# Kernel optimization log

Hardware: AMD Instinct MI355X
Metric: run time of the kernel (lower is better)

## Reference

```python
import jax, jax.numpy as jnp
from jax import lax
import numpy as np

D_MODEL = 4096
BATCH = 2
SEQ = 4096
DEPTH = 1

CTX_LEN = 256
GRID_W = 64
HG_HEADS = 16
HG_DIM = 128
HG_WIDTH = HG_HEADS * HG_DIM
RET_HEADS = 16
RET_DK = 128
RET_DV = 128
RET_QK_WIDTH = RET_HEADS * RET_DK
RET_V_WIDTH = RET_HEADS * RET_DV
RET_DECAY_EXP_MIN = 5.0
RET_DECAY_EXP_MAX = 12.0
D_FF = 4 * D_MODEL
CHUNK = 64
ROPE_BASE = 10000.0
EPS = 1e-6
ADALN_SCALE = 0.3
STATE_SPLITS = (HG_WIDTH, HG_WIDTH, HG_WIDTH, RET_QK_WIDTH, RET_V_WIDTH)
READ_SPLITS = (HG_WIDTH, HG_WIDTH, RET_QK_WIDTH, RET_V_WIDTH, D_MODEL, D_MODEL)
N_STATE_COLS = sum(STATE_SPLITS)
N_IN_COLS = N_STATE_COLS + sum(READ_SPLITS)


F32 = jnp.float32


def _rmsnorm(x, gain):
    xf = x.astype(F32)
    y = xf * lax.rsqrt(jnp.mean(xf * xf, axis=-1, keepdims=True) + EPS)
    return (y * gain.astype(F32)).astype(x.dtype)


def _head_rmsnorm(o, gain):
    return o * lax.rsqrt(jnp.mean(o * o, axis=-1, keepdims=True) + EPS) * gain.astype(F32)


def _head_layernorm(o):
    mu = jnp.mean(o, axis=-1, keepdims=True)
    oc = o - mu
    return oc * lax.rsqrt(jnp.mean(oc * oc, axis=-1, keepdims=True) + EPS)


def _split_cols(a, sizes):
    out, off = [], 0
    for s in sizes:
        out.append(a[..., off:off + s])
        off += s
    return out


def _split_heads(a, n_heads):
    b, t, w = a.shape
    return a.reshape(b, t, n_heads, w // n_heads).transpose(0, 2, 1, 3)


def _merge_heads(a):
    b, h, t, d = a.shape
    return a.transpose(0, 2, 1, 3).reshape(b, t, h * d)


def _flip(a):
    return None if a is None else jnp.flip(a, axis=2)


def _rope_2d(t_len):
    rows = t_len // GRID_W
    pos = jnp.arange(rows * GRID_W)
    row = (pos // GRID_W).astype(F32)
    col = (pos % GRID_W).astype(F32)
    n_freq = RET_DK // 4
    inv_freq = ROPE_BASE ** (-jnp.arange(n_freq, dtype=F32) / n_freq)
    ang = jnp.concatenate([row[:, None] * inv_freq, col[:, None] * inv_freq], axis=-1)
    return jnp.cos(ang), jnp.sin(ang)


def _apply_rope(a, cos, sin):
    a1, a2 = a[..., 0::2], a[..., 1::2]
    return jnp.stack([a1 * cos - a2 * sin, a1 * sin + a2 * cos], axis=-1).reshape(a.shape)


def _chunk_scan(q, k, v, log_f, s0):
    b, h, t, _ = k.shape
    n = t // CHUNK

    def to_chunks(a):
        return jnp.moveaxis(a.astype(F32).reshape(b, h, n, CHUNK, a.shape[-1]), 2, 0)

    kc, vc, fc = to_chunks(k), to_chunks(v), to_chunks(log_f)

    def update(state, ki, vi, cum):
        last = cum[..., -1:, :]
        k_dec = ki * jnp.exp(last - cum)
        return jnp.exp(last[..., 0, :])[..., None] * state + jnp.einsum('bhck,bhcv->bhkv', k_dec, vi)

    if q is None:
        def step_state(state, inp):
            ki, vi, fi = inp
            return update(state, ki, vi, jnp.cumsum(fi, axis=-2)), None
        s_final, _ = lax.scan(step_state, s0, (kc, vc, fc))
        return None, s_final

    qc = to_chunks(q)
    mask = jnp.tril(jnp.ones((CHUNK, CHUNK), dtype=bool))[:, :, None]

    def step(state, inp):
        qi, ki, vi, fi = inp
        cum = jnp.cumsum(fi, axis=-2)
        diff = jnp.where(mask, cum[..., :, None, :] - cum[..., None, :, :], -jnp.inf)
        decay = jnp.exp(diff)
        if fi.shape[-1] == 1:
            scores = jnp.einsum('bhtk,bhsk->bhts', qi, ki) * decay[..., 0]
        else:
            scores = jnp.einsum('bhtk,bhsk,bhtsk->bhts', qi, ki, decay)
        o = (jnp.einsum('bhck,bhkv->bhcv', qi * jnp.exp(cum), state)
             + jnp.einsum('bhts,bhsv->bhtv', scores, vi))
        return update(state, ki, vi, cum), o

    s_final, oc = lax.scan(step, s0, (qc, kc, vc, fc))
    return jnp.moveaxis(oc, 0, 2).reshape(b, h, t, -1), s_final


def _prefix_bidirectional_scan(q_ctx, k_ctx, v_ctx, lf_ctx, q_lat, k_lat, v_lat, lf_lat):
    b, h, _, dk = k_lat[0].shape
    dv = v_lat.shape[-1]
    zero = jnp.zeros((b, h, dk, dv), F32)
    oc_f, sc_f = _chunk_scan(q_ctx, k_ctx[0], v_ctx, lf_ctx[0], zero)
    oc_b, sc_b = _chunk_scan(_flip(q_ctx), _flip(k_ctx[1]), _flip(v_ctx), _flip(lf_ctx[1]), zero)
    ox_f, _ = _chunk_scan(q_lat, k_lat[0], v_lat, lf_lat[0], sc_f)
    ox_b, _ = _chunk_scan(_flip(q_lat), _flip(k_lat[1]), _flip(v_lat), _flip(lf_lat[1]), sc_b)
    o_ctx = None if q_ctx is None else oc_f + _flip(oc_b)
    return o_ctx, ox_f + _flip(ox_b)


def _state_inputs(p, lb, ret_log_decay, rope):
    hg_i, hg_f_fwd, hg_f_bwd, ret_k, ret_v = _split_cols(p, STATE_SPLITS)
    b, t, _ = p.shape

    def hgrn_gates(z, lbd):
        f = lbd + (1.0 - lbd) * jax.nn.sigmoid(z.astype(F32))
        return _split_heads(1.0 - f, HG_HEADS), _split_heads(jnp.log(f), HG_HEADS)

    k_f, lf_f = hgrn_gates(hg_f_fwd, lb[0])
    k_b, lf_b = hgrn_gates(hg_f_bwd, lb[1])
    rk = _split_heads(ret_k.astype(F32), RET_HEADS) * RET_DK ** -0.5
    if rope is not None:
        rk = _apply_rope(rk, *rope)
    rlf = [jnp.broadcast_to(ret_log_decay[d][None, :, None, None], (b, RET_HEADS, t, 1)) for d in range(2)]
    return dict(hg_i=_split_heads(hg_i, HG_HEADS), hg_k=(k_f, k_b), hg_lf=(lf_f, lf_b),
                ret_k=(rk, rk), ret_v=_split_heads(ret_v, RET_HEADS), ret_lf=(rlf[0], rlf[1]))


def _read_inputs(p, rope):
    hg_q, hg_g, ret_q, ret_g, gate_hgrn, gate_ret = _split_cols(p, READ_SPLITS)
    q_h = _split_heads(jax.nn.silu(hg_q.astype(F32)) * HG_DIM ** -0.5, HG_HEADS)
    q_r = _split_heads(ret_q.astype(F32), RET_HEADS)
    if rope is not None:
        q_r = _apply_rope(q_r, *rope)
    return dict(hg_q=q_h, hg_g=hg_g, ret_q=q_r, ret_g=ret_g, gate_hgrn=gate_hgrn, gate_ret=gate_ret)


def _mixer_output(hg_o, ret_o, rd, hg_gain, w_bh, w_br, w_o, dtype):
    y_hg = _merge_heads(_head_rmsnorm(hg_o, hg_gain)).astype(dtype) * jax.nn.silu(rd['hg_g'])
    y_ret = _merge_heads(_head_layernorm(ret_o)).astype(dtype) * jax.nn.silu(rd['ret_g'])
    merged = (jax.nn.sigmoid(rd['gate_hgrn']) * (y_hg @ w_bh)
              + jax.nn.sigmoid(rd['gate_ret']) * (y_ret @ w_br))
    return merged @ w_o


def _sq_relu_mlp(h, w1, w2):
    return jnp.square(jax.nn.relu(h @ w1)) @ w2


def setup_inputs(seed: int = 0) -> dict:
    key = jax.random.key(seed)
    ks = jax.random.split(key, 18)

    def nrm(k, shape, scale):
        return jax.random.normal(k, shape, F32) * scale

    e = np.linspace(RET_DECAY_EXP_MIN, RET_DECAY_EXP_MAX, RET_HEADS).astype(np.float32)
    base_logit = jnp.asarray(np.log(np.exp2(e) - 1.0).astype(np.float32))
    return {
        "x": nrm(ks[0], (BATCH, SEQ, D_MODEL), 1.0),
        "c": nrm(ks[1], (BATCH, D_MODEL), 1.0),
        "ctx": nrm(ks[2], (BATCH, CTX_LEN, D_MODEL), 1.0),
        "c_ctx": nrm(ks[3], (D_MODEL,), 1.0),
        "w_mod": nrm(ks[4], (DEPTH, D_MODEL, 6 * D_MODEL), ADALN_SCALE * D_MODEL ** -0.5),
        "b_mod": nrm(ks[5], (DEPTH, 6 * D_MODEL), 0.02),
        "norm1_g": 1.0 + nrm(ks[6], (DEPTH, D_MODEL), 0.02),
        "norm2_g": 1.0 + nrm(ks[7], (DEPTH, D_MODEL), 0.02),
        "w_in": nrm(ks[8], (DEPTH, D_MODEL, N_IN_COLS), D_MODEL ** -0.5),
        "hg_lb_logits": nrm(ks[9], (DEPTH + 1, 2, HG_WIDTH), 0.1),
        "hg_norm_g": 1.0 + nrm(ks[10], (DEPTH, HG_DIM), 0.02),
        "ret_decay_logit": base_logit + nrm(ks[11], (DEPTH, 2, RET_HEADS), 0.1),
        "w_branch_hgrn": nrm(ks[12], (DEPTH, HG_WIDTH, D_MODEL), HG_WIDTH ** -0.5),
        "w_branch_ret": nrm(ks[13], (DEPTH, RET_V_WIDTH, D_MODEL), RET_V_WIDTH ** -0.5),
        "w_out": nrm(ks[14], (DEPTH, D_MODEL, D_MODEL), D_MODEL ** -0.5),
        "w_ff1": nrm(ks[15], (DEPTH, D_MODEL, D_FF), D_MODEL ** -0.5),
        "w_ff2": nrm(ks[16], (DEPTH, D_FF, D_MODEL), D_FF ** -0.5),
        "final_norm_g": 1.0 + nrm(ks[17], (D_MODEL,), 0.02),
    }


def reference(x, c, ctx, c_ctx, w_mod, b_mod, norm1_g, norm2_g, w_in, hg_lb_logits, hg_norm_g,
              ret_decay_logit, w_branch_hgrn, w_branch_ret, w_out, w_ff1, w_ff2, final_norm_g):
    rope = _rope_2d(x.shape[1])
    lower_bounds = jnp.cumsum(jax.nn.softmax(hg_lb_logits.astype(F32), axis=0), axis=0)[:DEPTH]
    ret_log_decay = jax.nn.log_sigmoid(ret_decay_logit.astype(F32))
    silu_c = jax.nn.silu(c)
    silu_cc = jax.nn.silu(c_ctx)

    for layer in range(DEPTH):
        keep_ctx = layer + 1 < DEPTH
        mod_x = (silu_c @ w_mod[layer] + b_mod[layer])[:, None, :]
        mod_c = silu_cc @ w_mod[layer] + b_mod[layer]
        shift1_x, scale1_x, gate1_x, shift2_x, scale2_x, gate2_x = jnp.split(mod_x, 6, axis=-1)
        shift1_c, scale1_c, gate1_c, shift2_c, scale2_c, gate2_c = jnp.split(mod_c, 6, axis=-1)

        h_x = _rmsnorm(x, norm1_g[layer]) * (1.0 + scale1_x) + shift1_x
        h_c = _rmsnorm(ctx, norm1_g[layer]) * (1.0 + scale1_c) + shift1_c
        p_x = h_x @ w_in[layer]
        p_c = h_c @ (w_in[layer] if keep_ctx else w_in[layer][:, :N_STATE_COLS])
        st_x = _state_inputs(p_x[..., :N_STATE_COLS], lower_bounds[layer], ret_log_decay[layer], rope)
        st_c = _state_inputs(p_c[..., :N_STATE_COLS], lower_bounds[layer], ret_log_decay[layer], None)
        rd_x = _read_inputs(p_x[..., N_STATE_COLS:], rope)
        rd_c = _read_inputs(p_c[..., N_STATE_COLS:], None) if keep_ctx else None

        hg_ctx, hg_lat = _prefix_bidirectional_scan(
            None if rd_c is None else rd_c['hg_q'], st_c['hg_k'], st_c['hg_i'], st_c['hg_lf'],
            rd_x['hg_q'], st_x['hg_k'], st_x['hg_i'], st_x['hg_lf'])
        ret_ctx, ret_lat = _prefix_bidirectional_scan(
            None if rd_c is None else rd_c['ret_q'], st_c['ret_k'], st_c['ret_v'], st_c['ret_lf'],
            rd_x['ret_q'], st_x['ret_k'], st_x['ret_v'], st_x['ret_lf'])

        out_x = _mixer_output(hg_lat, ret_lat, rd_x, hg_norm_g[layer], w_branch_hgrn[layer],
                              w_branch_ret[layer], w_out[layer], x.dtype)
        x = x + gate1_x * out_x
        h2_x = _rmsnorm(x, norm2_g[layer]) * (1.0 + scale2_x) + shift2_x
        x = x + gate2_x * _sq_relu_mlp(h2_x, w_ff1[layer], w_ff2[layer])

        if keep_ctx:
            out_c = _mixer_output(hg_ctx, ret_ctx, rd_c, hg_norm_g[layer], w_branch_hgrn[layer],
                                  w_branch_ret[layer], w_out[layer], ctx.dtype)
            ctx = ctx + gate1_c * out_c
            h2_c = _rmsnorm(ctx, norm2_g[layer]) * (1.0 + scale2_c) + shift2_c
            ctx = ctx + gate2_c * _sq_relu_mlp(h2_c, w_ff1[layer], w_ff2[layer])

    return _rmsnorm(x, final_norm_g)
```

## Files before the change

### kernel.hip

```cpp
#include <hip/hip_runtime.h>
#include <cstdio>
#include <cstdint>

namespace pg8 {
#define PG8_LAS __attribute__((address_space(3)))
typedef unsigned short bf16_t;
typedef short bf16x8 __attribute__((ext_vector_type(8)));
typedef float f32x4 __attribute__((ext_vector_type(4)));
typedef unsigned u32x4 __attribute__((ext_vector_type(4)));
constexpr int BM = 256, BK = 64, HALF = 128, HTB = HALF * BK * 2  , STAGE_BYTES = 8 * HTB, NXCD = 8, WGM = 8;

__host__ __device__ __forceinline__ int lds_byte(int r, int c) { const int st = (r >> 4) * 2 + (c >> 5), rr = r & 15, cc = c & 31, ob = rr * 64 + cc * 2; return st * 1024 + (ob ^ (((ob >> 9) & 1) << 5)); }
__host__ __device__ __forceinline__ void stage_rc(int b, int& R, int& C) { const int st = b / 1024, sb = b % 1024, swz = sb ^ (((sb >> 9) & 1) << 5); R = (st >> 1) * 16 + swz / 64; C = (st & 1) * 32 + (swz % 64) / 2; }
__host__ __device__ __forceinline__ int perm32(int rho) { const int n = rho >> 4, i = rho & 15; return 8 * (i >> 2) + 4 * n + (i & 3); }

struct Unit { int pm, pn, am, bn, kind; };
struct Gemm { const bf16_t* A; const bf16_t* Bt; int K; };

struct StaticOrder {
    int nM, nN, nwg, G, c;
    __host__ __device__ void init(int M, int N, int G_, int c_) { nM = M / BM; nN = N / BM; nwg = nM * nN; G = G_; c = c_; }
    __host__ __device__ bool tile(long L, Unit& u) const {
        if (L >= nwg) return false;
        int wgid = (int)L; { const int q = nwg / NXCD, r = nwg % NXCD, xcd = wgid % NXCD, off = wgid / NXCD; wgid = (xcd < r ? xcd * (q + 1) : r * (q + 1) + (xcd - r) * q) + off; }
        const int nig = WGM * nN, gid = wgid / nig, fm = gid * WGM, gsz = (nM - fm) < WGM ? (nM - fm) : WGM;
        u.pm = fm + ((wgid % nig) % gsz); u.pn = (wgid % nig) / gsz; u.am = u.pm; u.bn = u.pn; u.kind = 0; return true;
    }
    __host__ __device__ bool next(int i, Unit& u) const { return tile((long)i * G + c, u); }
};

typedef __bf16 bf16x2_t __attribute__((ext_vector_type(2)));
typedef float f32x2_t __attribute__((ext_vector_type(2)));
__device__ __forceinline__ unsigned cvt_pk_bf16(float lo, float hi) { const f32x2_t f = {lo, hi}; return __builtin_bit_cast(unsigned, __builtin_convertvector(f, bf16x2_t)); }

template <class Epi, class Sched, bool ALIGN_EPI = true>
__device__ __forceinline__ void gemm_phase(PG8_LAS unsigned char* lds, const Gemm g, const Sched& S, const Epi& E) {
    const int tid = threadIdx.x, wid = __builtin_amdgcn_readfirstlane(tid >> 6), lane = tid & 63, wr = wid >> 2, wc = wid & 3, fr = lane & 15, fq = lane >> 4;
    const int K = g.K, nt = K / BK;
    unsigned voffA[2], voffB[2];
#pragma unroll
    for (int i = 0; i < 2; ++i) { int R, C; stage_rc(tid * 16 + i * 8192, R, C); const int Rb = Epi::PERM ? ((R & ~31) + perm32(R & 31)) : R;
        voffA[i] = (unsigned)(R * K + C) * 2u; voffB[i] = (unsigned)(Rb * K + C) * 2u; }
    const size_t kstep = (size_t)(BK * 2);
    const size_t hstep = (size_t)HALF * K * 2;
    const size_t tstep = 2 * hstep;
    const unsigned ldsw = (unsigned)wid * 1024u;
    const int aoff = lds_byte(wr * 64 + fr, fq * 8), boff = lds_byte(wc * 32 + fr, fq * 8);
#define PG8_SA(b, h) (((b) * 2 + (h)) * HTB)
#define PG8_SB(b, h) ((4 + (b) * 2 + (h)) * HTB)
#define PG8_STAGE(bufoff, gbase, voff) do { _Pragma("unroll") for (int _i = 0; _i < 2; ++_i) \
        __builtin_amdgcn_global_load_lds((const unsigned*)((const char*)(gbase) + (voff)[_i]), (PG8_LAS unsigned*)(lds + (bufoff) + ldsw + _i * 8192), 16, 0, 0); } while (0)
#define PG8_LDA(dst, b, h) do { _Pragma("unroll") for (int m = 0; m < 4; ++m) _Pragma("unroll") for (int k = 0; k < 2; ++k) dst[m][k] = *(const PG8_LAS bf16x8*)(lds + PG8_SA(b, h) + aoff + m * 2048 + k * 1024); } while (0)
#define PG8_LDB(dst, b, h) do { _Pragma("unroll") for (int n = 0; n < 2; ++n) _Pragma("unroll") for (int k = 0; k < 2; ++k) dst[n][k] = *(const PG8_LAS bf16x8*)(lds + PG8_SB(b, h) + boff + n * 2048 + k * 1024); } while (0)
#define PG8_MMA(ai, bj, At, Bt) do { __builtin_amdgcn_s_setprio(1); _Pragma("unroll") for (int m = 0; m < 4; ++m) _Pragma("unroll") for (int n = 0; n < 2; ++n) _Pragma("unroll") for (int k = 0; k < 2; ++k) \
        acc[ai][bj][m][n] = __builtin_amdgcn_mfma_f32_16x16x32_bf16(Bt[n][k], At[m][k], acc[ai][bj][m][n], 0, 0, 0); __builtin_amdgcn_s_setprio(0); } while (0)
#define PG8_WAIT_V(n) asm volatile("s_waitcnt vmcnt(" #n ")" ::: "memory")
#define PG8_WAIT_L(n) asm volatile("s_waitcnt lgkmcnt(" #n ")" ::: "memory")
#define PG8_BAR __builtin_amdgcn_s_barrier()
#define PG8_SCHED __builtin_amdgcn_sched_barrier(0)
    Unit cur, nxt; int ui = 0;
    if (!S.next(0, cur)) return;
    f32x4 acc[2][2][4][2];
#pragma unroll
    for (int a = 0; a < 2; ++a)
#pragma unroll
        for (int b = 0; b < 2; ++b)
#pragma unroll
            for (int m = 0; m < 4; ++m)
#pragma unroll
                for (int n = 0; n < 2; ++n) acc[a][b][m][n] = (f32x4){0.f, 0.f, 0.f, 0.f};
    bf16x8 At[4][2], B0[2][2], B1[2][2];
    const char* cA = (const char*)g.A + (size_t)cur.am * tstep; const char* cB = (const char*)g.Bt + (size_t)cur.bn * tstep;
    PG8_STAGE(PG8_SB(0, 0), cB, voffB); PG8_STAGE(PG8_SB(0, 1), cB + hstep, voffB); PG8_STAGE(PG8_SA(0, 0), cA, voffA); PG8_STAGE(PG8_SA(0, 1), cA + hstep, voffA);
    if (wr == 1) PG8_BAR;
    PG8_WAIT_V(2); PG8_BAR;
    PG8_STAGE(PG8_SB(1, 0), cB + kstep, voffB); PG8_STAGE(PG8_SA(1, 0), cA + kstep, voffA); PG8_STAGE(PG8_SB(1, 1), cB + hstep + kstep, voffB);
    PG8_WAIT_V(6); PG8_BAR;
    for (;;) {
        const bool has_next = S.next(ui + 1, nxt);
        const char* nA = has_next ? (const char*)g.A + (size_t)nxt.am * tstep : cA; const char* nB = has_next ? (const char*)g.Bt + (size_t)nxt.bn * tstep : cB;
        for (int t = 0; t < nt; t += 2) {
            const bool last = (t == nt - 2);
            const char* a1 = cA + (size_t)(t + 1) * kstep;
            const char* a2 = last ? nA : cA + (size_t)(t + 2) * kstep; const char* b2 = last ? nB : cB + (size_t)(t + 2) * kstep;
            const char* a3 = a2 + kstep; const char* b3 = b2 + kstep;
            PG8_LDB(B0, 0, 0); PG8_LDB(B1, 0, 1); PG8_SCHED; PG8_LDA(At, 0, 0); PG8_STAGE(PG8_SA(1, 1), a1 + hstep, voffA);
            PG8_WAIT_V(8); PG8_WAIT_L(0); PG8_BAR; PG8_MMA(0, 0, At, B0); PG8_MMA(0, 1, At, B1); PG8_BAR; PG8_SCHED;
            PG8_LDA(At, 0, 1); PG8_STAGE(PG8_SB(0, 0), b2, voffB); PG8_STAGE(PG8_SB(0, 1), b2 + hstep, voffB); PG8_STAGE(PG8_SA(0, 0), a2, voffA);
            PG8_WAIT_V(8); PG8_WAIT_L(0); PG8_BAR; PG8_MMA(1, 0, At, B0); PG8_MMA(1, 1, At, B1); PG8_BAR; PG8_SCHED;
            PG8_LDB(B0, 1, 0); PG8_LDB(B1, 1, 1); PG8_SCHED; PG8_LDA(At, 1, 0); PG8_STAGE(PG8_SA(0, 1), a2 + hstep, voffA);
            PG8_WAIT_V(8); PG8_WAIT_L(0); PG8_BAR; PG8_MMA(0, 0, At, B0); PG8_MMA(0, 1, At, B1); PG8_BAR; PG8_SCHED;
            PG8_LDA(At, 1, 1); PG8_STAGE(PG8_SB(1, 0), b3, voffB); PG8_STAGE(PG8_SB(1, 1), b3 + hstep, voffB); PG8_STAGE(PG8_SA(1, 0), a3, voffA);
            PG8_WAIT_V(8); PG8_WAIT_L(0); PG8_BAR; PG8_MMA(1, 0, At, B0); PG8_MMA(1, 1, At, B1); PG8_BAR; PG8_SCHED;
        }
        if constexpr (ALIGN_EPI) { if (wr == 0) PG8_BAR; }
        const bool reset = E(acc, cur, wr, wc, fr, fq);
        if (!has_next) break;
        if (reset) {
#pragma unroll
            for (int a = 0; a < 2; ++a)
#pragma unroll
                for (int b = 0; b < 2; ++b)
#pragma unroll
                    for (int m = 0; m < 4; ++m)
#pragma unroll
                        for (int n = 0; n < 2; ++n) acc[a][b][m][n] = (f32x4){0.f, 0.f, 0.f, 0.f};
        }
        cur = nxt; cA = nA; cB = nB; ++ui;
        if constexpr (ALIGN_EPI) { if (wr == 1) PG8_BAR; }
    }
    PG8_WAIT_V(0);
    if constexpr (!ALIGN_EPI) { if (wr == 0) PG8_BAR; }
    PG8_BAR;
#undef PG8_SA
#undef PG8_SB
#undef PG8_STAGE
#undef PG8_LDA
#undef PG8_LDB
#undef PG8_MMA
#undef PG8_WAIT_V
#undef PG8_WAIT_L
#undef PG8_BAR
#undef PG8_SCHED
}
}

constexpr int NWAVES = 8;
constexpr int D = 4096, NB = 2, T = 4096, M = NB * T, CT = 256, MC = NB * CT, MA = M + MC;
constexpr int NH = 16, HD = 128, HW = NH * HD, NIN = 26624, NSTATE = 10240, DFF = 16384, NMOD = 6 * D;
// ... 159 lines not shown
    const int gt = blockIdx.x * 512 + F.tid, GT = F.G * 512;
    { float* LB = (float*)(ws + WS_LB); const float* lg = in[9];
      for (int i = gt; i < 2 * HW; i += GT) { const float l0 = lg[i], l1 = lg[2 * HW + i]; LB[i] = 1.f / (1.f + expf(l1 - l0)); } }
    if (gt < 2 * NH) ((float*)(ws + WS_LAM))[gt] = -log1pf(expf(-in[11][gt]));
    { float* COS = (float*)(ws + WS_COS); float* SIN = (float*)(ws + WS_SIN);
      for (int i = gt; i < T * 64; i += GT) { const int t = i >> 6, j = i & 63, fi = j & 31; const int pos = (j < 32) ? (t >> 6) : (t & 63);
          const float inv = powf(10000.0f, -(float)fi / 32.0f); const float ang = (float)pos * inv; float s, c; sincosf(ang, &s, &c); COS[i] = c; SIN[i] = s; } }
    {
        LAS float* sv = (LAS float*)(F.lds);
        LAS float* red = (LAS float*)(F.lds + 49152);
        for (int i = F.tid; i < 3 * D; i += 512) { const int v = i / D, k = i % D; const float x = (v < 2) ? in[1][v * D + k] : in[3][k]; sv[i] = x / (1.0f + expf(-x)); }
        __syncthreads();
        float* MOD = (float*)(ws + WS_MOD);
        for (int item = blockIdx.x; item < NMOD / 96; item += F.G) {
            const int ks = F.tid / 24, cg = F.tid % 24;
            if (F.tid < 504) {
                f32x4 a0 = {0.f, 0.f, 0.f, 0.f}, a1 = a0, a2 = a0;
                const float* wp = in[4] + 96 * item + 4 * cg;
#pragma unroll 8
                for (int k = ks; k < D; k += 21) { const f32x4 w = *(const GAS f32x4*)(wp + (size_t)k * NMOD); a0 += w * sv[k]; a1 += w * sv[D + k]; a2 += w * sv[2 * D + k]; }
#pragma unroll
                for (int j = 0; j < 4; ++j) { red[(ks * 3 + 0) * 96 + 4 * cg + j] = a0[j]; red[(ks * 3 + 1) * 96 + 4 * cg + j] = a1[j]; red[(ks * 3 + 2) * 96 + 4 * cg + j] = a2[j]; }
            }
            __syncthreads();
            if (F.tid < 288) { const int v = F.tid / 96, n = F.tid % 96; float s = 0.f;
                for (int q = 0; q < 21; ++q) s += red[(q * 3 + v) * 96 + n];
                MOD[v * NMOD + 96 * item + n] = s + in[5][96 * item + n]; }
            __syncthreads();
        }
    }
    {
        LAS float* scr = (LAS float*)(F.lds + F.wave * 16384);
        const int gw = blockIdx.x * NWAVES + F.wave, NGW = F.G * NWAVES;
        constexpr int I_IN = (D / 64) * (NIN / 32), I_BR = (HW / 64) * (D / 32), I_O = (D / 64) * (D / 32), I_1 = (D / 64) * (DFF / 32), I_2 = (DFF / 64) * (D / 32);
        constexpr int NITEMS = I_IN + 2 * I_BR + I_O + I_1 + I_2;
        bf16* WIN = (bf16*)(ws + WS_WIN); bf16* WBR = (bf16*)(ws + WS_WBR); bf16* WO = (bf16*)(ws + WS_WO); bf16* WF1 = (bf16*)(ws + WS_WF1); bf16* WF2 = (bf16*)(ws + WS_WF2);
        for (int it = gw; it < NITEMS; it += NGW) {
            int r = it;
            if (r < I_IN) { p0_transpose_item(in[8], NIN, WIN, D, 0, scr, r, F.lane); continue; } r -= I_IN;
            if (r < I_BR) { p0_transpose_item(in[12], D, WBR, HW, 0, scr, r, F.lane); continue; } r -= I_BR;
            if (r < I_BR) { p0_transpose_item(in[13], D, WBR, HW, D, scr, r, F.lane); continue; } r -= I_BR;
            if (r < I_O) { p0_transpose_item(in[14], D, WO, D, 0, scr, r, F.lane); continue; } r -= I_O;
            if (r < I_1) { p0_transpose_item(in[15], DFF, WF1, D, 0, scr, r, F.lane); continue; } r -= I_1;
            p0_transpose_item(in[16], D, WF2, DFF, 0, scr, r, F.lane);
        }
    }
}

__device__ __forceinline__ void rms_mod_row(int lane, const float* xrow, const float* g, const float* shift, const float* scale, bf16* orow) {
    const GAS f32x4* xr = (const GAS f32x4*)xrow + lane;
    f32x4 v[16]; float s = 0.f;
#pragma unroll
    for (int j = 0; j < 16; ++j) { v[j] = xr[64 * j]; s += (v[j].x * v[j].x + v[j].y * v[j].y) + (v[j].z * v[j].z + v[j].w * v[j].w); }
    const float rstd = 1.0f / sqrtf(wave_sum(s) * (1.0f / D) + EPS);
    const GAS f32x4* g4 = (const GAS f32x4*)g + lane; const GAS f32x4* sh4 = (const GAS f32x4*)shift + lane; const GAS f32x4* sc4 = (const GAS f32x4*)scale + lane;
    GAS v2u* o8 = (GAS v2u*)orow + lane;
#pragma unroll
    for (int j = 0; j < 16; ++j) { const f32x4 gg = g4[64 * j], sh = sh4[64 * j], sc = sc4[64 * j];
        const f32x4 o = v[j] * rstd * gg * (sc + 1.0f) + sh;
        v2u w; w.x = pk2(o.x, o.y); w.y = pk2(o.z, o.w); o8[64 * j] = w; }
}
__device__ __forceinline__ void rms_final_row(int lane, float* row, const float* g) {
    GAS f32x4* xr = (GAS f32x4*)row + lane;
    f32x4 v[16]; float s = 0.f;
#pragma unroll
    for (int j = 0; j < 16; ++j) { v[j] = xr[64 * j]; s += (v[j].x * v[j].x + v[j].y * v[j].y) + (v[j].z * v[j].z + v[j].w * v[j].w); }
    const float rstd = 1.0f / sqrtf(wave_sum(s) * (1.0f / D) + EPS);
    const GAS f32x4* g4 = (const GAS f32x4*)g + lane;
#pragma unroll
    for (int j = 0; j < 16; ++j) xr[64 * j] = v[j] * rstd * g4[64 * j];
}

template <int N> __device__ __forceinline__ float dpp_shr(float v) { return __builtin_bit_cast(float, __builtin_amdgcn_update_dpp(0, __builtin_bit_cast(int, v), 0x110 + N, 0xf, 0xf, false)); }
__device__ __forceinline__ float row_scan16(float v) { v += dpp_shr<1>(v); v += dpp_shr<2>(v); v += dpp_shr<4>(v); v += dpp_shr<8>(v); return v; }
template <int N> __device__ __forceinline__ float dpp_ror(float v) { return __builtin_bit_cast(float, __builtin_amdgcn_update_dpp(0, __builtin_bit_cast(int, v), 0x120 + N, 0xf, 0xf, false)); }
__device__ __forceinline__ float row_sum16(float v) { v += dpp_ror<8>(v); v += dpp_ror<4>(v); v += dpp_ror<2>(v); v += dpp_ror<1>(v); return v; }
struct EpiIn {
// ... 86 lines not shown
                        const float lamf = ((const float*)(ws + WS_LAM))[hd], lamb = ((const float*)(ws + WS_LAM))[NH + hd];
                        const int pos = m * 16 + fr;
                        const float cf = (float)(pos + 1) * lamf, cb = (float)(64 - pos) * lamb;
                        const float sf = __expf(SEC == 3 ? -cf : cf), sb = __expf(SEC == 3 ? -cb : cb);
                        bf16* dstf = (bf16*)(ws + (SEC == 3 ? (isctx ? (WS_CX + 5 * 2 * MiB) : WS_KR) : WS_QR)) + hoff;
                        bf16* dstb = (bf16*)(ws + (SEC == 3 ? (isctx ? (WS_CX + 2 * 2 * MiB) : WS_KRB) : WS_QRB)) + hoff;
                        v4u w; w.x = pg8::cvt_pk_bf16(v[0] * sf, v[1] * sf); w.y = pg8::cvt_pk_bf16(v[2] * sf, v[3] * sf); w.z = pg8::cvt_pk_bf16(v[4] * sf, v[5] * sf); w.w = pg8::cvt_pk_bf16(v[6] * sf, v[7] * sf);
                        *(GAS v4u*)dstf = w;
                        v4u x; x.x = pg8::cvt_pk_bf16(v[0] * sb, v[1] * sb); x.y = pg8::cvt_pk_bf16(v[2] * sb, v[3] * sb); x.z = pg8::cvt_pk_bf16(v[4] * sb, v[5] * sb); x.w = pg8::cvt_pk_bf16(v[6] * sb, v[7] * sb);
                        *(GAS v4u*)dstb = x;
                    } else if constexpr (SEC == 5) {
#pragma unroll
                        for (int e = 0; e < 8; ++e) v[e] = v[e] * sigmoidf_(v[e]) * RS;
                        bf16* dst = (bf16*)(ws + WS_QH) + hoff;
                        v4u w; w.x = pg8::cvt_pk_bf16(v[0], v[1]); w.y = pg8::cvt_pk_bf16(v[2], v[3]); w.z = pg8::cvt_pk_bf16(v[4], v[5]); w.w = pg8::cvt_pk_bf16(v[6], v[7]);
                        *(GAS v4u*)dst = w;
                    } else if constexpr (SEC == 6 || SEC == 8) {
#pragma unroll
                        for (int e = 0; e < 8; ++e) v[e] = v[e] * sigmoidf_(v[e]);
                        bf16* dst = (bf16*)(ws + (SEC == 6 ? WS_GH : WS_GR)) + (size_t)r * HW + hd * HD + j0;
                        v4u w; w.x = pg8::cvt_pk_bf16(v[0], v[1]); w.y = pg8::cvt_pk_bf16(v[2], v[3]); w.z = pg8::cvt_pk_bf16(v[4], v[5]); w.w = pg8::cvt_pk_bf16(v[6], v[7]);
                        *(GAS v4u*)dst = w;
                    } else {
#pragma unroll
                        for (int e = 0; e < 8; ++e) v[e] = sigmoidf_(v[e]);
                        bf16* dst = (bf16*)(ws + (SEC == 9 ? WS_SGH : WS_SGR)) + (size_t)r * D + ts * 256 + bj * 128 + j0;
                        v4u w; w.x = pg8::cvt_pk_bf16(v[0], v[1]); w.y = pg8::cvt_pk_bf16(v[2], v[3]); w.z = pg8::cvt_pk_bf16(v[4], v[5]); w.w = pg8::cvt_pk_bf16(v[6], v[7]);
                        *(GAS v4u*)dst = w;
                    }
                }
            }
    }
    __device__ __forceinline__ bool operator()(pg8::f32x4 (&acc)[2][2][4][2], const pg8::Unit& u, int wr, int wc, int fr, int fq) const {
        { int ln; asm volatile("v_mbcnt_lo_u32_b32 %0, -1, 0\n\tv_mbcnt_hi_u32_b32 %0, -1, %0" : "=v"(ln)); fr = ln & 15; fq = ln >> 4; }
        asm volatile("" : "+s"(wr), "+s"(wc));
        const int pn = u.pn;
        if (pn < 72) { const int sec = pn >> 3, ts = pn & 7;
            switch (sec) {
                case 0: run<0>(acc, u, ts, wr, wc, fr, fq); break;
                case 1: run<1>(acc, u, ts, wr, wc, fr, fq); break;
                case 2: run<2>(acc, u, ts, wr, wc, fr, fq); break;
                case 3: run<3>(acc, u, ts, wr, wc, fr, fq); break;
                case 4: run<4>(acc, u, ts, wr, wc, fr, fq); break;
                case 5: run<5>(acc, u, ts, wr, wc, fr, fq); break;
                case 6: run<6>(acc, u, ts, wr, wc, fr, fq); break;
                case 7: run<7>(acc, u, ts, wr, wc, fr, fq); break;
                default: run<8>(acc, u, ts, wr, wc, fr, fq); break;
            }
        } else if (pn < 88) run<9>(acc, u, pn - 72, wr, wc, fr, fq);
        else run<10>(acc, u, pn - 88, wr, wc, fr, fq);
        return true;
    }
};
struct InOrder {
    pg8::StaticOrder so;
    __device__ void init(int G, int c) { so.init(M, NIN, G, c); }
    __device__ bool next(int i, pg8::Unit& u) const {
        const long L = (long)i * so.G + so.c;
        if (L < so.nwg) return so.tile(L, u);
        const int j = (int)(L - so.nwg); if (j >= 2 * (NSTATE / 256)) return false;
        u.pm = 32 + (j & 1); u.pn = j >> 1; u.am = u.pm; u.bn = u.pn; u.kind = 0; return true;
    }
};
struct EpiMerge {
    static constexpr bool PERM = true;
    const bf16* SGH; const bf16* SGR; bf16* OUT;
    __device__ __forceinline__ bool operator()(pg8::f32x4 (&acc)[2][2][4][2], const pg8::Unit& u, int wr, int wc, int fr, int fq) const {
        const int row0 = u.pm * 256 + wr * 64 + fr, col0 = u.pn * 256 + wc * 32 + 8 * fq;
#pragma unroll
        for (int ai = 0; ai < 2; ++ai)
#pragma unroll
            for (int m = 0; m < 4; ++m) {
                const size_t ro = (size_t)(row0 + ai * 128 + m * 16) * D + col0;
#pragma unroll
                for (int bj = 0; bj < 2; ++bj) {
                    const v4u gr = *(const GAS v4u*)(SGR + ro + bj * 128);
                    float sr[8] = {bflo(gr.x), bfhi(gr.x), bflo(gr.y), bfhi(gr.y), bflo(gr.z), bfhi(gr.z), bflo(gr.w), bfhi(gr.w)};
#pragma unroll
                    for (int e = 0; e < 8; ++e) sr[e] = fmaxf(sr[e], 1e-30f);
                    if (u.kind == 0) {
                        const v4u gh = *(const GAS v4u*)(SGH + ro + bj * 128);
                        const float sh[8] = {bflo(gh.x), bfhi(gh.x), bflo(gh.y), bfhi(gh.y), bflo(gh.z), bfhi(gh.z), bflo(gh.w), bfhi(gh.w)};
#pragma unroll
                        for (int e = 0; e < 4; ++e) { acc[ai][bj][m][0][e] *= sh[e] / sr[e]; acc[ai][bj][m][1][e] *= sh[4 + e] / sr[4 + e]; }
                    } else {
                        const pg8::f32x4 v0 = acc[ai][bj][m][0], v1 = acc[ai][bj][m][1];
                        v4u w; w.x = pg8::cvt_pk_bf16(v0[0] * sr[0], v0[1] * sr[1]); w.y = pg8::cvt_pk_bf16(v0[2] * sr[2], v0[3] * sr[3]);
                        w.z = pg8::cvt_pk_bf16(v1[0] * sr[4], v1[1] * sr[5]); w.w = pg8::cvt_pk_bf16(v1[2] * sr[6], v1[3] * sr[7]);
                        *(GAS v4u*)(OUT + ro + bj * 128) = w;
                    }
                }
            }
        return u.kind != 0;
    }
};
struct MergeOrder {
    pg8::StaticOrder so;
    __device__ void init(int G, int c) { so.init(M, D, G, c); }
    __device__ bool next(int i, pg8::Unit& u) const {
        if (!so.next(i >> 1, u)) return false;
        u.kind = i & 1; u.am = u.pm + u.kind * (M / 256); u.bn = u.pn + u.kind * (D / 256); return true;
    }
};
struct EpiResGate {
    static constexpr bool PERM = false;
    const float* base; const float* gate  ; float* out;
    __device__ __forceinline__ bool operator()(pg8::f32x4 (&acc)[2][2][4][2], const pg8::Unit& u, int wr, int wc, int fr, int fq) const {
        const int row0 = u.pm * 256 + wr * 64 + fr, col0 = u.pn * 256 + wc * 32 + 4 * fq;
        const float* gp = gate + (size_t)(u.pm >> 4) * NMOD + col0;
        f32x4 gv[2][2];
#pragma unroll
        for (int bj = 0; bj < 2; ++bj)
#pragma unroll
            for (int n = 0; n < 2; ++n) gv[bj][n] = *(const GAS f32x4*)(gp + bj * 128 + n * 16);
#pragma unroll
        for (int ai = 0; ai < 2; ++ai)
#pragma unroll
            for (int m = 0; m < 4; ++m) { const size_t ro = (size_t)(row0 + ai * 128 + m * 16) * D + col0;
#pragma unroll
                for (int bj = 0; bj < 2; ++bj)
#pragma unroll
                    for (int n = 0; n < 2; ++n) { const f32x4 bs = *(const GAS f32x4*)(base + ro + bj * 128 + n * 16);
                        *(GAS f32x4*)(out + ro + bj * 128 + n * 16) = bs + gv[bj][n] * acc[ai][bj][m][n]; }
                asm volatile("" ::: "memory"); }
        return true;
    }
};
struct EpiRelu2 {
    static constexpr bool PERM = true;
    bf16* O;
    __device__ __forceinline__ bool operator()(pg8::f32x4 (&acc)[2][2][4][2], const pg8::Unit& u, int wr, int wc, int fr, int fq) const {
        const int row0 = u.pm * 256 + wr * 64 + fr, col0 = u.pn * 256 + wc * 32 + 8 * fq;
#pragma unroll
        for (int ai = 0; ai < 2; ++ai)
#pragma unroll
            for (int m = 0; m < 4; ++m) { bf16* rowp = O + (size_t)(row0 + ai * 128 + m * 16) * DFF + col0;
#pragma unroll
                for (int bj = 0; bj < 2; ++bj) { pg8::f32x4 v0 = acc[ai][bj][m][0], v1 = acc[ai][bj][m][1];
#pragma unroll
                    for (int e = 0; e < 4; ++e) { const float a = fmaxf(v0[e], 0.f), c = fmaxf(v1[e], 0.f); v0[e] = a * a; v1[e] = c * c; }
                    v4u w; w.x = pg8::cvt_pk_bf16(v0[0], v0[1]); w.y = pg8::cvt_pk_bf16(v0[2], v0[3]); w.z = pg8::cvt_pk_bf16(v1[0], v1[1]); w.w = pg8::cvt_pk_bf16(v1[2], v1[3]);
                    *(GAS v4u*)(rowp + bj * 128) = w; } }
        return true;
    }
};

constexpr int SC_QE = 0, SC_KE = 16384, SC_VV = 32768, SC_ST = 49152, SC_EL = 49152 + 2 * 17408, SC_END = SC_EL + 512;
static_assert(SC_END <= RING_BYTES, "scan LDS");
__device__ __forceinline__ unsigned off_b(unsigned row, unsigned ch) { return 256u * row + 16u * (ch ^ (((row & 3u) << 2) | ((row >> 2) & 3u))); }
__device__ __forceinline__ s16x4 tr_rd(LAS unsigned char* p) { return __builtin_amdgcn_ds_read_tr16_b64_v4i16((LAS s16x4*)p); }
__device__ __forceinline__ void scan_mfma(LAS unsigned char* L, LAS bf16* STc, LAS bf16* STn, LAS float* EL, bf16* Og, bool isc, int dir, size_t tok0_, int h, int vh, int w, int c16, int g, int qq, int pp, int tt, int vp, f32x4 (&accS)[4]) {
        if (!isc) {
            bf16x8 Qf[4];
#pragma unroll
            for (int ks = 0; ks < 4; ++ks) Qf[ks] = *(const LAS bf16x8*)(L + SC_QE + off_b(16 * tt + c16, 4 * ks + g));
            f32x4 sc[4];
#pragma unroll
            for (int a = 0; a < 4; ++a) { sc[a] = (f32x4){0.f, 0.f, 0.f, 0.f};
#pragma unroll
                for (int ks = 0; ks < 4; ++ks) { const bf16x8 Af = *(const LAS bf16x8*)(L + SC_KE + off_b(16 * a + c16, 4 * ks + g));
                    sc[a] = __builtin_amdgcn_mfma_f32_16x16x32_bf16(Af, Qf[ks], sc[a], 0, 0, 0); }
                const int tcol = 16 * tt + c16;
#pragma unroll
                for (int i = 0; i < 4; ++i) { const int sidx = 16 * a + 4 * g + i; const bool keep = dir ? (sidx >= tcol) : (sidx <= tcol); sc[a][i] = keep ? sc[a][i] : 0.f; }
// ... 138 lines not shown
        float y[8];
#pragma unroll
        for (int e = 0; e < 8; ++e) y[e] = o[e] * rstd * (br ? 1.0f : gn[e]) * gt[e];
        v4u wv; wv.x = pk2(y[0], y[1]); wv.y = pk2(y[2], y[3]); wv.z = pk2(y[4], y[5]); wv.w = pk2(y[6], y[7]);
        *(GAS v4u*)((bf16*)(ws + WS_Y + (size_t)br * 32 * MiB) + eo) = wv;
    }
}

struct Args { const float* in[18]; float* out; unsigned char* ws; int ph_lo, ph_hi; };
__global__ void __launch_bounds__(NWAVES * 64, 2) fwd_kernel(Args args) {
    extern __shared__ __attribute__((aligned(16))) unsigned char lds[];
    Frame F;
    F.lds = (LAS unsigned char*)lds;
    F.MISC = (volatile LAS unsigned*)(F.lds + MISC_OFF);
    F.tid = threadIdx.x; F.lane = F.tid & 63; F.wave = __builtin_amdgcn_readfirstlane(F.tid >> 6);
    F.G = gridDim.x;
#pragma unroll
    for (int i = 0; i < 18; ++i) F.in[i] = args.in[i];
    F.out = args.out; F.ws = args.ws;
    unsigned char* ws = args.ws;
    F.ctl = (gu32*)(ws + WS_CTL);
    for (int u = F.tid; u < (LDS_BYTES - LDSCTL_OFF) / 4; u += NWAVES * 64) ((LAS unsigned*)(F.lds + LDSCTL_OFF))[u] = 0u;
    __syncthreads();
    XcdBarrier bar; bar.bar = (unsigned*)(F.ctl + CW_BAR); bar.x = 0; bar.st = nullptr;
    if (!MK_SPLIT) bar = xcd_barrier_post((unsigned*)(F.ctl + CW_BAR), F.MISC + 8);
    const int lo = args.ph_lo, hi = args.ph_hi;
#define IN(k) (lo <= (k) && (k) < hi)
#define SEAM(k) do { if (IN(k) && IN((k) + 1)) xcd_barrier(bar); } while (0)
    const int gw = blockIdx.x * NWAVES + F.wave, NGW = F.G * NWAVES;
    float* MOD = (float*)(ws + WS_MOD);

    if (IN(0)) { _Pragma("unroll") DUP(0) { p0_prologue(F); __syncthreads(); } }
    SEAM(0);
    F.tid = threadIdx.x; asm volatile("" : "+v"(F.tid)); F.lane = F.tid & 63;
    if (IN(1)) {
        bf16* ACT = (bf16*)(ws + WS_ACT);
        for (int r = gw; r < MA; r += NGW) {
            const bool isx = r < M; const int mv = isx ? (r / T) : 2;
            const float* xrow = isx ? args.in[0] + (size_t)r * D : args.in[2] + (size_t)(r - M) * D;
            rms_mod_row(F.lane, xrow, args.in[6], MOD + (size_t)mv * NMOD + 0 * D, MOD + (size_t)mv * NMOD + 1 * D, ACT + (size_t)r * D);
        }
    }
    SEAM(1);
    if (IN(2)) {
        pg8::Gemm g{(const bf16*)(ws + WS_ACT), (const bf16*)(ws + WS_WIN), D}; InOrder S; S.init(F.G, (int)blockIdx.x);
        EpiIn E{ws, args.in[11]};
        _Pragma("unroll") DUP(2) { pg8::gemm_phase<EpiIn, InOrder>(F.lds + RING_OFF, g, S, E); }
    }
    SEAM(2);
    F.tid = threadIdx.x; asm volatile("" : "+v"(F.tid)); F.lane = F.tid & 63;
    if (IN(3)) { _Pragma("unroll") DUP(3) { for (int u = blockIdx.x; u < 256; u += F.G) scan_unit(F, u); } }
    SEAM(3);
    F.tid = threadIdx.x; asm volatile("" : "+v"(F.tid)); F.lane = F.tid & 63;
    if (IN(4)) { p4_combine(F); }
    SEAM(4);
    if (IN(5)) {
        pg8::Gemm g{(const bf16*)(ws + WS_Y), (const bf16*)(ws + WS_WBR), HW}; MergeOrder S; S.init(F.G, (int)blockIdx.x);
        EpiMerge E{(const bf16*)(ws + WS_SGH), (const bf16*)(ws + WS_SGR), (bf16*)(ws + WS_ACT)};
        pg8::gemm_phase<EpiMerge, MergeOrder>(F.lds + RING_OFF, g, S, E);
    }
    SEAM(5);
    if (IN(6)) {
        pg8::Gemm g{(const bf16*)(ws + WS_ACT), (const bf16*)(ws + WS_WO), D}; pg8::StaticOrder S; S.init(M, D, F.G, (int)blockIdx.x);
        EpiResGate E{args.in[0], MOD + 2 * D, (float*)(ws + WS_X1)};
        pg8::gemm_phase<EpiResGate, pg8::StaticOrder>(F.lds + RING_OFF, g, S, E);
    }
    SEAM(6);
    F.tid = threadIdx.x; asm volatile("" : "+v"(F.tid)); F.lane = F.tid & 63;
    if (IN(7)) {
        bf16* ACT = (bf16*)(ws + WS_ACT); const float* X1 = (const float*)(ws + WS_X1);
        for (int r = gw; r < M; r += NGW) { const int mv = r / T;
            rms_mod_row(F.lane, X1 + (size_t)r * D, args.in[7], MOD + (size_t)mv * NMOD + 3 * D, MOD + (size_t)mv * NMOD + 4 * D, ACT + (size_t)r * D); }
    }
    SEAM(7);
    if (IN(8)) {
        pg8::Gemm g{(const bf16*)(ws + WS_ACT), (const bf16*)(ws + WS_WF1), D}; pg8::StaticOrder S; S.init(M, DFF, F.G, (int)blockIdx.x);
        EpiRelu2 E{(bf16*)(ws + WS_FFA)};
        _Pragma("unroll") DUP(8) { pg8::gemm_phase<EpiRelu2, pg8::StaticOrder>(F.lds + RING_OFF, g, S, E); }
    }
    SEAM(8);
    if (IN(9)) {
        pg8::Gemm g{(const bf16*)(ws + WS_FFA), (const bf16*)(ws + WS_WF2), DFF}; pg8::StaticOrder S; S.init(M, D, F.G, (int)blockIdx.x);
        EpiResGate E{(const float*)(ws + WS_X1), MOD + 5 * D, args.out};
        pg8::gemm_phase<EpiResGate, pg8::StaticOrder>(F.lds + RING_OFF, g, S, E);
    }
    SEAM(9);
    F.tid = threadIdx.x; asm volatile("" : "+v"(F.tid)); F.lane = F.tid & 63;
    if (IN(10)) {
        for (int r = gw; r < M; r += NGW) rms_final_row(F.lane, args.out + (size_t)r * D, args.in[17]);
    }
#undef IN
#undef SEAM
}

extern "C" void kernel_launch(void* const* d_in, const int* in_sizes, int n_in, void* d_out, int out_size, void* d_ws, size_t ws_size, hipStream_t stream) {
    static int grid = 0;
    if (grid == 0) {
        if (n_in != 18 || in_sizes[0] != M * D || out_size != M * D || ws_size < WS_END) { fprintf(stderr, "kernel_launch: unexpected shapes / workspace (%d inputs, in0 %d, out %d, ws %zu < %zu)\n", n_in, n_in > 0 ? in_sizes[0] : -1, out_size, ws_size, (size_t)WS_END); grid = -1; return; }
        int dev = 0, cus = 0, per_cu = 0;
        if (hipGetDevice(&dev) != hipSuccess || hipDeviceGetAttribute(&cus, hipDeviceAttributeMultiprocessorCount, dev) != hipSuccess) { grid = -1; return; }
        if (hipFuncSetAttribute((const void*)fwd_kernel, hipFuncAttributeMaxDynamicSharedMemorySize, LDS_BYTES) != hipSuccess) { fprintf(stderr, "kernel_launch: hipFuncSetAttribute failed\n"); grid = -1; return; }
        if (hipOccupancyMaxActiveBlocksPerMultiprocessor(&per_cu, (const void*)fwd_kernel, NWAVES * 64, LDS_BYTES) != hipSuccess || per_cu < 1)
            fprintf(stderr, "kernel_launch: note: occupancy query reports %d workgroups per CU\n", per_cu);
        (void)hipGetLastError();
        grid = cus;
    }
    if (grid < 0) return;
    if (hipMemsetAsync((char*)d_ws + WS_CTL, 0, CTL_ZERO_BYTES, stream) != hipSuccess) return;
    Args a{};
    for (int i = 0; i < 18; ++i) a.in[i] = (const float*)d_in[i];
    a.out = (float*)d_out; a.ws = (unsigned char*)d_ws;
#if MK_SPLIT
    for (int p = 0; p < N_PHASES; ++p) { a.ph_lo = p; a.ph_hi = p + 1; hipLaunchKernelGGL(fwd_kernel, dim3(grid), dim3(NWAVES * 64), LDS_BYTES, stream, a); }
#else
    a.ph_lo = 0; a.ph_hi = N_PHASES;
    hipLaunchKernelGGL(fwd_kernel, dim3(grid), dim3(NWAVES * 64), LDS_BYTES, stream, a);
#endif
    const hipError_t le = hipPeekAtLastError();
    if (le != hipSuccess) fprintf(stderr, "kernel_launch: launch failed: %s\n", hipGetErrorName(le));
}
// ... 1 lines not shown
```

Before: 4.517 ms.

## Defer non-input weight transposes into a work-stealing pool after input GEMM

The prologue now transposes only the input-projection weights. The transposes for the branch, output and MLP weights move into a dynamic atomic-counter pool that blocks drain after finishing the input GEMM, so they overlap with that phase's tail instead of delaying the first GEMM. Lane and thread indices are also recomputed via mbcnt rather than kept live from threadIdx, which lowers register pressure across phases. The pool needs a zeroed control counter and adds atomic traffic, and it may lengthen phase 2 if its load balance is poor.

```diff
diff --git a/kernel.hip b/kernel.hip
--- a/kernel.hip
+++ b/kernel.hip
@@ -14,6 +14,7 @@
 __host__ __device__ __forceinline__ void stage_rc(int b, int& R, int& C) { const int st = b / 1024, sb = b % 1024, swz = sb ^ (((sb >> 9) & 1) << 5); R = (st >> 1) * 16 + swz / 64; C = (st & 1) * 32 + (swz % 64) / 2; }
 __host__ __device__ __forceinline__ int perm32(int rho) { const int n = rho >> 4, i = rho & 15; return 8 * (i >> 2) + 4 * n + (i & 3); }
 
+__device__ __forceinline__ int lane_now() { int ln; asm volatile("v_mbcnt_lo_u32_b32 %0, -1, 0\n\tv_mbcnt_hi_u32_b32 %0, -1, %0" : "=v"(ln)); return ln; }
 struct Unit { int pm, pn, am, bn, kind; };
 struct Gemm { const bf16_t* A; const bf16_t* Bt; int K; };
 
@@ -34,8 +35,8 @@
 __device__ __forceinline__ unsigned cvt_pk_bf16(float lo, float hi) { const f32x2_t f = {lo, hi}; return __builtin_bit_cast(unsigned, __builtin_convertvector(f, bf16x2_t)); }
 
 template <class Epi, class Sched, bool ALIGN_EPI = true>
-__device__ __forceinline__ void gemm_phase(PG8_LAS unsigned char* lds, const Gemm g, const Sched& S, const Epi& E) {
-    const int tid = threadIdx.x, wid = __builtin_amdgcn_readfirstlane(tid >> 6), lane = tid & 63, wr = wid >> 2, wc = wid & 3, fr = lane & 15, fq = lane >> 4;
+__device__ __forceinline__ void gemm_phase(PG8_LAS unsigned char* lds, const Gemm g, const Sched& S, const Epi& E, int wid_in) {
+    const int wid = __builtin_amdgcn_readfirstlane(wid_in), lane = lane_now(), tid = wid * 64 + lane, wr = wid >> 2, wc = wid & 3, fr = lane & 15, fq = lane >> 4;
     const int K = g.K, nt = K / BK;
     unsigned voffA[2], voffB[2];
 #pragma unroll
@@ -94,7 +95,7 @@
             PG8_WAIT_V(8); PG8_WAIT_L(0); PG8_BAR; PG8_MMA(1, 0, At, B0); PG8_MMA(1, 1, At, B1); PG8_BAR; PG8_SCHED;
         }
         if constexpr (ALIGN_EPI) { if (wr == 0) PG8_BAR; }
-        const bool reset = E(acc, cur, wr, wc, fr, fq);
+        const bool reset = E(acc, cur, wr, wc, 0, 0);
         if (!has_next) break;
         if (reset) {
 #pragma unroll
@@ -320,17 +321,30 @@
     {
         LAS float* scr = (LAS float*)(F.lds + F.wave * 16384);
         const int gw = blockIdx.x * NWAVES + F.wave, NGW = F.G * NWAVES;
-        constexpr int I_IN = (D / 64) * (NIN / 32), I_BR = (HW / 64) * (D / 32), I_O = (D / 64) * (D / 32), I_1 = (D / 64) * (DFF / 32), I_2 = (DFF / 64) * (D / 32);
-        constexpr int NITEMS = I_IN + 2 * I_BR + I_O + I_1 + I_2;
-        bf16* WIN = (bf16*)(ws + WS_WIN); bf16* WBR = (bf16*)(ws + WS_WBR); bf16* WO = (bf16*)(ws + WS_WO); bf16* WF1 = (bf16*)(ws + WS_WF1); bf16* WF2 = (bf16*)(ws + WS_WF2);
-        for (int it = gw; it < NITEMS; it += NGW) {
-            int r = it;
-            if (r < I_IN) { p0_transpose_item(in[8], NIN, WIN, D, 0, scr, r, F.lane); continue; } r -= I_IN;
-            if (r < I_BR) { p0_transpose_item(in[12], D, WBR, HW, 0, scr, r, F.lane); continue; } r -= I_BR;
-            if (r < I_BR) { p0_transpose_item(in[13], D, WBR, HW, D, scr, r, F.lane); continue; } r -= I_BR;
-            if (r < I_O) { p0_transpose_item(in[14], D, WO, D, 0, scr, r, F.lane); continue; } r -= I_O;
-            if (r < I_1) { p0_transpose_item(in[15], DFF, WF1, D, 0, scr, r, F.lane); continue; } r -= I_1;
-            p0_transpose_item(in[16], D, WF2, DFF, 0, scr, r, F.lane);
+        constexpr int I_IN = (D / 64) * (NIN / 32);
+        bf16* WIN = (bf16*)(ws + WS_WIN);
+        for (int it = gw; it < I_IN; it += NGW) p0_transpose_item(in[8], NIN, WIN, D, 0, scr, it, F.lane);
+    }
+}
+constexpr int CW_POOL = 2048;
+__device__ __forceinline__ void deferred_pool(Frame& F) {
+    constexpr int I_BR = (HW / 64) * (D / 32), I_O = (D / 64) * (D / 32), I_1 = (D / 64) * (DFF / 32), I_2 = (DFF / 64) * (D / 32);
+    constexpr int NDEF = 2 * I_BR + I_O + I_1 + I_2, BATCH = 4;
+    unsigned char* ws = F.ws;
+    LAS float* scr = (LAS float*)(F.lds + F.wave * 16384);
+    bf16* WBR = (bf16*)(ws + WS_WBR); bf16* WO = (bf16*)(ws + WS_WO); bf16* WF1 = (bf16*)(ws + WS_WF1); bf16* WF2 = (bf16*)(ws + WS_WF2);
+    for (;;) {
+        unsigned base = 0;
+        if (F.lane == 0) base = __hip_atomic_fetch_add((unsigned*)(F.ctl + CW_POOL), (unsigned)BATCH, __ATOMIC_RELAXED, __HIP_MEMORY_SCOPE_AGENT);
+        base = __builtin_amdgcn_readfirstlane(base);
+        if (base >= (unsigned)NDEF) break;
+        for (int q = 0; q < BATCH; ++q) {
+            int r = (int)base + q; if (r >= NDEF) break;
+            if (r < I_BR) { p0_transpose_item(F.in[12], D, WBR, HW, 0, scr, r, F.lane); continue; } r -= I_BR;
+            if (r < I_BR) { p0_transpose_item(F.in[13], D, WBR, HW, D, scr, r, F.lane); continue; } r -= I_BR;
+            if (r < I_O) { p0_transpose_item(F.in[14], D, WO, D, 0, scr, r, F.lane); continue; } r -= I_O;
+            if (r < I_1) { p0_transpose_item(F.in[15], DFF, WF1, D, 0, scr, r, F.lane); continue; } r -= I_1;
+            p0_transpose_item(F.in[16], D, WF2, DFF, 0, scr, r, F.lane);
         }
     }
 }
@@ -483,7 +497,7 @@
             }
     }
     __device__ __forceinline__ bool operator()(pg8::f32x4 (&acc)[2][2][4][2], const pg8::Unit& u, int wr, int wc, int fr, int fq) const {
-        { int ln; asm volatile("v_mbcnt_lo_u32_b32 %0, -1, 0\n\tv_mbcnt_hi_u32_b32 %0, -1, %0" : "=v"(ln)); fr = ln & 15; fq = ln >> 4; }
+        { const int ln = pg8::lane_now(); fr = ln & 15; fq = ln >> 4; }
         asm volatile("" : "+s"(wr), "+s"(wc));
         const int pn = u.pn;
         if (pn < 72) { const int sec = pn >> 3, ts = pn & 7;
@@ -517,6 +531,7 @@
     static constexpr bool PERM = true;
     const bf16* SGH; const bf16* SGR; bf16* OUT;
     __device__ __forceinline__ bool operator()(pg8::f32x4 (&acc)[2][2][4][2], const pg8::Unit& u, int wr, int wc, int fr, int fq) const {
+        { const int ln = pg8::lane_now(); fr = ln & 15; fq = ln >> 4; }
         const int row0 = u.pm * 256 + wr * 64 + fr, col0 = u.pn * 256 + wc * 32 + 8 * fq;
 #pragma unroll
         for (int ai = 0; ai < 2; ++ai)
@@ -557,6 +572,7 @@
     static constexpr bool PERM = false;
     const float* base; const float* gate  ; float* out;
     __device__ __forceinline__ bool operator()(pg8::f32x4 (&acc)[2][2][4][2], const pg8::Unit& u, int wr, int wc, int fr, int fq) const {
+        { const int ln = pg8::lane_now(); fr = ln & 15; fq = ln >> 4; }
         const int row0 = u.pm * 256 + wr * 64 + fr, col0 = u.pn * 256 + wc * 32 + 4 * fq;
         const float* gp = gate + (size_t)(u.pm >> 4) * NMOD + col0;
         f32x4 gv[2][2];
@@ -581,6 +597,7 @@
     static constexpr bool PERM = true;
     bf16* O;
     __device__ __forceinline__ bool operator()(pg8::f32x4 (&acc)[2][2][4][2], const pg8::Unit& u, int wr, int wc, int fr, int fq) const {
+        { const int ln = pg8::lane_now(); fr = ln & 15; fq = ln >> 4; }
         const int row0 = u.pm * 256 + wr * 64 + fr, col0 = u.pn * 256 + wc * 32 + 8 * fq;
 #pragma unroll
         for (int ai = 0; ai < 2; ++ai)
@@ -785,7 +802,7 @@
 
     if (IN(0)) { _Pragma("unroll") DUP(0) { p0_prologue(F); __syncthreads(); } }
     SEAM(0);
-    F.tid = threadIdx.x; asm volatile("" : "+v"(F.tid)); F.lane = F.tid & 63;
+    F.lane = pg8::lane_now(); F.tid = F.wave * 64 + F.lane;
     if (IN(1)) {
         bf16* ACT = (bf16*)(ws + WS_ACT);
         for (int r = gw; r < MA; r += NGW) {
@@ -798,28 +815,30 @@
     if (IN(2)) {
         pg8::Gemm g{(const bf16*)(ws + WS_ACT), (const bf16*)(ws + WS_WIN), D}; InOrder S; S.init(F.G, (int)blockIdx.x);
         EpiIn E{ws, args.in[11]};
-        _Pragma("unroll") DUP(2) { pg8::gemm_phase<EpiIn, InOrder>(F.lds + RING_OFF, g, S, E); }
+        _Pragma("unroll") DUP(2) { pg8::gemm_phase<EpiIn, InOrder>(F.lds + RING_OFF, g, S, E, F.wave); }
+        F.lane = pg8::lane_now(); F.tid = F.wave * 64 + F.lane;
+        deferred_pool(F);
     }
     SEAM(2);
-    F.tid = threadIdx.x; asm volatile("" : "+v"(F.tid)); F.lane = F.tid & 63;
+    F.lane = pg8::lane_now(); F.tid = F.wave * 64 + F.lane;
     if (IN(3)) { _Pragma("unroll") DUP(3) { for (int u = blockIdx.x; u < 256; u += F.G) scan_unit(F, u); } }
     SEAM(3);
-    F.tid = threadIdx.x; asm volatile("" : "+v"(F.tid)); F.lane = F.tid & 63;
+    F.lane = pg8::lane_now(); F.tid = F.wave * 64 + F.lane;
     if (IN(4)) { p4_combine(F); }
     SEAM(4);
     if (IN(5)) {
         pg8::Gemm g{(const bf16*)(ws + WS_Y), (const bf16*)(ws + WS_WBR), HW}; MergeOrder S; S.init(F.G, (int)blockIdx.x);
         EpiMerge E{(const bf16*)(ws + WS_SGH), (const bf16*)(ws + WS_SGR), (bf16*)(ws + WS_ACT)};
-        pg8::gemm_phase<EpiMerge, MergeOrder>(F.lds + RING_OFF, g, S, E);
+        pg8::gemm_phase<EpiMerge, MergeOrder>(F.lds + RING_OFF, g, S, E, F.wave);
     }
     SEAM(5);
     if (IN(6)) {
         pg8::Gemm g{(const bf16*)(ws + WS_ACT), (const bf16*)(ws + WS_WO), D}; pg8::StaticOrder S; S.init(M, D, F.G, (int)blockIdx.x);
         EpiResGate E{args.in[0], MOD + 2 * D, (float*)(ws + WS_X1)};
-        pg8::gemm_phase<EpiResGate, pg8::StaticOrder>(F.lds + RING_OFF, g, S, E);
+        pg8::gemm_phase<EpiResGate, pg8::StaticOrder>(F.lds + RING_OFF, g, S, E, F.wave);
     }
     SEAM(6);
-    F.tid = threadIdx.x; asm volatile("" : "+v"(F.tid)); F.lane = F.tid & 63;
+    F.lane = pg8::lane_now(); F.tid = F.wave * 64 + F.lane;
     if (IN(7)) {
         bf16* ACT = (bf16*)(ws + WS_ACT); const float* X1 = (const float*)(ws + WS_X1);
         for (int r = gw; r < M; r += NGW) { const int mv = r / T;
@@ -829,16 +848,16 @@
     if (IN(8)) {
         pg8::Gemm g{(const bf16*)(ws + WS_ACT), (const bf16*)(ws + WS_WF1), D}; pg8::StaticOrder S; S.init(M, DFF, F.G, (int)blockIdx.x);
         EpiRelu2 E{(bf16*)(ws + WS_FFA)};
-        _Pragma("unroll") DUP(8) { pg8::gemm_phase<EpiRelu2, pg8::StaticOrder>(F.lds + RING_OFF, g, S, E); }
+        _Pragma("unroll") DUP(8) { pg8::gemm_phase<EpiRelu2, pg8::StaticOrder>(F.lds + RING_OFF, g, S, E, F.wave); }
     }
     SEAM(8);
     if (IN(9)) {
         pg8::Gemm g{(const bf16*)(ws + WS_FFA), (const bf16*)(ws + WS_WF2), DFF}; pg8::StaticOrder S; S.init(M, D, F.G, (int)blockIdx.x);
         EpiResGate E{(const float*)(ws + WS_X1), MOD + 5 * D, args.out};
-        pg8::gemm_phase<EpiResGate, pg8::StaticOrder>(F.lds + RING_OFF, g, S, E);
+        pg8::gemm_phase<EpiResGate, pg8::StaticOrder>(F.lds + RING_OFF, g, S, E, F.wave);
     }
     SEAM(9);
-    F.tid = threadIdx.x; asm volatile("" : "+v"(F.tid)); F.lane = F.tid & 63;
+    F.lane = pg8::lane_now(); F.tid = F.wave * 64 + F.lane;
     if (IN(10)) {
         for (int r = gw; r < M; r += NGW) rms_final_row(F.lane, args.out + (size_t)r * D, args.in[17]);
     }
```

Measured after the change: 4.471 ms. Within noise of the previous version (-1.0%).
